# Optimization experiments

Hardware: AMD Instinct MI355X
Metric: run time of the kernel (lower is better)

## Reference

```python
import math
import jax, jax.numpy as jnp
from jax import lax
import numpy as np

D_MODEL = 1024
BATCH = 4
SEQ = 8192
DEPTH = 2
DEC_BATCH = 16
DEC_SEQ = 4096

HEAD_DIM = 64
GW = D_MODEL // 4
N_HEADS = GW // HEAD_DIM
MLA_Q_RANK = D_MODEL // 4
MLA_KV_RANK = D_MODEL // 8
MLA_NOPE_DIM = HEAD_DIM
MLA_ROPE_DIM = HEAD_DIM // 2
MLA_V_DIM = HEAD_DIM
ROPE_BASE = 10000.0
ATTN_BLOCK = 128
GRID_W = 64
NA_KH_MAX = 8
NA_KW = 16
NA_QROWS = 2
NA_QCOL = 16
NA_KCOL = 32
HG_CHUNK = 32
RW_W_RANK = 64
RW_A_RANK = 64
RW_G_RANK = 128
RW_DECAY_SCALE = math.exp(-0.5)
RW_GN_EPS = 64e-5
N_EXPERTS = 16
D_EXPERT = 512
CAPACITY = 2
D_PLE = 256
ALPHA = (2 * DEPTH) ** 0.25
BETA = (8 * DEPTH) ** -0.25
A_COLS = MLA_Q_RANK + MLA_KV_RANK + MLA_ROPE_DIM
B_COLS = 3 * GW
C_COLS = 5 * GW
D_COLS = 3 * GW + 2 * RW_W_RANK + 2 * RW_A_RANK + RW_G_RANK
D_IN = A_COLS + B_COLS + C_COLS + D_COLS
F32 = jnp.float32


def _split(z, widths):
    return jnp.split(z, np.cumsum(widths)[:-1].tolist(), axis=-1)


def _rmsnorm(x, g, eps=1e-6):
    xf = x.astype(F32)
    y = xf * lax.rsqrt(jnp.mean(xf * xf, axis=-1, keepdims=True) + eps)
    return (y * g.astype(F32)).astype(x.dtype)


def _layernorm(x, g, b, eps=1e-5):
    xf = x.astype(F32)
    mu = jnp.mean(xf, axis=-1, keepdims=True)
    var = jnp.mean(jnp.square(xf - mu), axis=-1, keepdims=True)
    return ((xf - mu) * lax.rsqrt(var + eps) * g.astype(F32) + b.astype(F32)).astype(x.dtype)


def _rope(x, cos, sin):
    xf = x.astype(F32)
    x1, x2 = jnp.split(xf, 2, axis=-1)
    return jnp.concatenate([x1 * cos - x2 * sin, x1 * sin + x2 * cos], axis=-1).astype(x.dtype)


def _bidir(fwd, bwd):
    return jnp.stack([fwd, jnp.flip(bwd, axis=1)])


def _merge_dirs(o):
    return o[0] + jnp.flip(o[1], axis=1)


def _heads(t):
    return t.reshape(t.shape[:-1] + (N_HEADS, HEAD_DIM))


def _mla(zA, gq, gkv, wuq, wuk, wuv):
    B, N, _ = zA.shape
    cq, ckv, kr = _split(zA, (MLA_Q_RANK, MLA_KV_RANK, MLA_ROPE_DIM))
    q = (_rmsnorm(cq, gq) @ wuq).reshape(B, N, N_HEADS, MLA_NOPE_DIM + MLA_ROPE_DIM)
    q_nope, q_rope = q[..., :MLA_NOPE_DIM], q[..., MLA_NOPE_DIM:]
    ckv = _rmsnorm(ckv, gkv)
    k_nope = (ckv @ wuk).reshape(B, N, N_HEADS, MLA_NOPE_DIM)
    v = (ckv @ wuv).reshape(B, N, N_HEADS, MLA_V_DIM)
    inv_freq = ROPE_BASE ** (-jnp.arange(0, MLA_ROPE_DIM, 2, dtype=F32) / MLA_ROPE_DIM)
    ang = jnp.arange(N, dtype=F32)[:, None] * inv_freq[None, :]
    cos, sin = jnp.cos(ang), jnp.sin(ang)
    q_rope = _rope(q_rope, cos[:, None, :], sin[:, None, :])
    k_rope = _rope(kr, cos, sin)
    scale = (MLA_NOPE_DIM + MLA_ROPE_DIM) ** -0.5
    nb = N // ATTN_BLOCK
    qn = q_nope.reshape(B, nb, ATTN_BLOCK, N_HEADS, MLA_NOPE_DIM).transpose(1, 0, 2, 3, 4)
    qr = q_rope.reshape(B, nb, ATTN_BLOCK, N_HEADS, MLA_ROPE_DIM).transpose(1, 0, 2, 3, 4)

    def block(args):
        qn_b, qr_b = args
        s = (jnp.einsum('bqhd,bkhd->bhqk', qn_b, k_nope)
             + jnp.einsum('bqhr,bkr->bhqk', qr_b, k_rope)).astype(F32) * scale
        pr = jax.nn.softmax(s, axis=-1).astype(v.dtype)
        return jnp.einsum('bhqk,bkhd->bqhd', pr, v)

    o = lax.map(block, (qn, qr))
    return o.transpose(1, 0, 2, 3, 4).reshape(B, N, N_HEADS * MLA_V_DIM)


def _neighbourhood_attention(zB, bias):
    B, N, _ = zB.shape
    rows = N // GRID_W
    kh = min(NA_KH_MAX, rows)
    kbh = min(kh + NA_QROWS - 1, rows)
    n_rb = rows // NA_QROWS
    n_cb = GRID_W // NA_QCOL
    q, k, v = _split(zB, (GW, GW, GW))
    grid = lambda t: t.reshape(B, rows, GRID_W, N_HEADS, HEAD_DIM)
    q = grid(q * (HEAD_DIM ** -0.5)).reshape(B, rows, n_cb, NA_QCOL, N_HEADS, HEAD_DIM)
    qcol = np.arange(n_cb)[:, None] * NA_QCOL + np.arange(NA_QCOL)[None, :]
    kstart = np.clip(np.arange(n_cb) * NA_QCOL - NA_KW // 2, 0, GRID_W - NA_KCOL)
    kcol = kstart[:, None] + np.arange(NA_KCOL)[None, :]
    k = grid(k)[:, :, kcol]
    v = grid(v)[:, :, kcol]
    cstart = np.clip(qcol - NA_KW // 2, 0, GRID_W - NA_KW)
    col_ok = (kcol[:, None, :] >= cstart[..., None]) & (kcol[:, None, :] < cstart[..., None] + NA_KW)
    dcol = np.clip(kcol[:, None, :] - qcol[..., None] + NA_KW - 1, 0, 2 * NA_KW - 2)

    def row_block(rb):
        qrow = rb * NA_QROWS + jnp.arange(NA_QROWS)
        rstart = jnp.clip(qrow - kh // 2, 0, rows - kh)
        k0 = jnp.clip(rstart[0], 0, rows - kbh)
        krow = k0 + jnp.arange(kbh)
        row_ok = (krow[None, :] >= rstart[:, None]) & (krow[None, :] < rstart[:, None] + kh)
        drow = jnp.clip(krow[None, :] - qrow[:, None] + NA_KH_MAX - 1, 0, 2 * NA_KH_MAX - 2)
        q_b = lax.dynamic_slice_in_dim(q, rb * NA_QROWS, NA_QROWS, axis=1)
        k_b = lax.dynamic_slice_in_dim(k, k0, kbh, axis=1)
        v_b = lax.dynamic_slice_in_dim(v, k0, kbh, axis=1)
        s = jnp.einsum('bicuhd,bjcwhd->bhciujw', q_b, k_b).astype(F32)
        s = s + bias[:, drow[None, :, None, :, None], dcol[:, None, :, None, :]].astype(F32)
        mask = row_ok[None, :, None, :, None] & col_ok[:, None, :, None, :]
        s = jnp.where(mask, s, -jnp.inf)
        pr = jax.nn.softmax(s.reshape(s.shape[:-2] + (kbh * NA_KCOL,)), axis=-1)
        pr = pr.reshape(s.shape).astype(v.dtype)
        return jnp.einsum('bhciujw,bjcwhd->bicuhd', pr, v_b)

    o = lax.map(row_block, jnp.arange(n_rb))
    return o.transpose(1, 0, 2, 3, 4, 5, 6).reshape(B, N, GW)


def _hgrn2(zC, lb, gnorm):
    B, N, _ = zC.shape
    L = HG_CHUNK
    nc = N // L
    zf = zC.astype(F32)
    q, f_fw, f_bw, i_in, g = _split(zf, (GW,) * 5)
    lb = lb.astype(F32)
    f_fw = lb[0] + (1.0 - lb[0]) * jax.nn.sigmoid(f_fw)
    f_bw = lb[1] + (1.0 - lb[1]) * jax.nn.sigmoid(f_bw)

    def chunked(t):
        return _heads(t).reshape(2, B, nc, L, N_HEADS, HEAD_DIM).transpose(2, 0, 1, 4, 3, 5)

    qs = chunked(_bidir(q, q))
    ks = chunked(_bidir(1.0 - f_fw, 1.0 - f_bw))
    vs = chunked(_bidir(i_in, i_in))
    gs = chunked(_bidir(jnp.log(f_fw), jnp.log(f_bw)))
    tri = np.tril(np.ones((L, L), dtype=bool))[:, :, None]

    def step(S, inp):
        qc, kc, vc, gc = inp
        b = jnp.cumsum(gc, axis=-2)
        o_inter = jnp.einsum('zbhtd,zbhdv->zbhtv', qc * jnp.exp(b), S)
        diff = b[..., :, None, :] - b[..., None, :, :]
        dec = jnp.exp(jnp.where(tri, diff, -jnp.inf))
        att = jnp.einsum('zbhtd,zbhsd,zbhtsd->zbhts', qc, kc, dec)
        o = o_inter + jnp.einsum('zbhts,zbhsv->zbhtv', att, vc)
        bl = b[..., -1:, :]
        S = (jnp.exp(bl)[..., 0, :, None] * S
             + jnp.einsum('zbhsd,zbhsv->zbhdv', kc * jnp.exp(bl - b), vc))
        return S, o

    S0 = jnp.zeros((2, B, N_HEADS, HEAD_DIM, HEAD_DIM), F32)
    _, o = lax.scan(step, S0, (qs, ks, vs, gs))
    o = o.transpose(1, 2, 0, 4, 3, 5).reshape(2, B, N, N_HEADS, HEAD_DIM)
    o = _rmsnorm(_merge_dirs(o), gnorm.reshape(N_HEADS, HEAD_DIM)).reshape(B, N, GW)
    return (o * jax.nn.silu(g)).astype(zC.dtype)


def _rwkv7(zD, mu, w0, w_up, a0, a_up, g_up, k_k, k_a, r_k, ln_w, ln_b):
    B, N, _ = zD.shape
    zf = zD.astype(F32)
    mu = mu.astype(F32)
    zp = jnp.pad(zf, ((0, 0), (1, 1), (0, 0)))
    zf = zf + mu[0] * (zp[:, :-2] - zf) + mu[1] * (zp[:, 2:] - zf)
    r, k, v, wdf, wdb, adf, adb, gd = _split(
        zf, (GW, GW, GW, RW_W_RANK, RW_W_RANK, RW_A_RANK, RW_A_RANK, RW_G_RANK))
    w0, w_up, a0, a_up = w0.astype(F32), w_up.astype(F32), a0.astype(F32), a_up.astype(F32)
    dec_f = jnp.exp(-RW_DECAY_SCALE * jax.nn.sigmoid(w0[0] + jnp.tanh(wdf) @ w_up[0]))
    dec_b = jnp.exp(-RW_DECAY_SCALE * jax.nn.sigmoid(w0[1] + jnp.tanh(wdb) @ w_up[1]))
    a_f = jax.nn.sigmoid(a0[0] + adf @ a_up[0])
    a_b = jax.nn.sigmoid(a0[1] + adb @ a_up[1])
    g = jax.nn.sigmoid(gd) @ g_up.astype(F32)
    r, k, v = _heads(r), _heads(k), _heads(v)
    dec_f, dec_b, a_f, a_b = _heads(dec_f), _heads(dec_b), _heads(a_f), _heads(a_b)
    kk = k * k_k.astype(F32).reshape(N_HEADS, HEAD_DIM)
    kk = kk / jnp.maximum(jnp.sqrt(jnp.sum(kk * kk, axis=-1, keepdims=True)), 1e-12)
    ka = k_a.astype(F32).reshape(N_HEADS, HEAD_DIM)
    kt_f = k * (1.0 + (a_f - 1.0) * ka)
    kt_b = k * (1.0 + (a_b - 1.0) * ka)
    tm = lambda t: t.transpose(2, 0, 1, 3, 4)
    xs = (tm(_bidir(r, r)), tm(_bidir(dec_f, dec_b)), tm(_bidir(kk, kk)),
          tm(_bidir(a_f, a_b)), tm(_bidir(kt_f, kt_b)), tm(_bidir(v, v)))

    def step(S, inp):
        r_t, w_t, kk_t, a_t, k_t, v_t = inp
        sa = jnp.einsum('zbhvk,zbhk->zbhv', S, -kk_t)
        S = (S * w_t[..., None, :] + sa[..., :, None] * (kk_t * a_t)[..., None, :]
             + v_t[..., :, None] * k_t[..., None, :])
        return S, jnp.einsum('zbhvk,zbhk->zbhv', S, r_t)

    S0 = jnp.zeros((2, B, N_HEADS, HEAD_DIM, HEAD_DIM), F32)
    _, o = lax.scan(step, S0, xs)
    o = _merge_dirs(o.transpose(1, 2, 0, 3, 4))
    o = _layernorm(o, ln_w.reshape(N_HEADS, HEAD_DIM), ln_b.reshape(N_HEADS, HEAD_DIM), RW_GN_EPS)
    bonus = jnp.sum(r * k * r_k.astype(F32).reshape(N_HEADS, HEAD_DIM), axis=-1, keepdims=True) * v
    return ((o + bonus).reshape(B, N, GW) * g).astype(zD.dtype)


def _expert_choice_ffn(x, w_router, w1, w3, w2):
    B, N, D = x.shape
    T = B * N
    xt = x.reshape(T, D)
    aff = jax.nn.softmax((xt @ w_router).astype(F32), axis=-1)
    cap = CAPACITY * T // N_EXPERTS
    gate, idx = lax.top_k(aff.T, cap)

    def body(y, e_in):
# ... rest of the reference not shown
```

## Files before the change

### kernel.hip

```cpp
#include <hip/hip_runtime.h>
#include <hip/hip_cooperative_groups.h>
#include <cstdio>
#include <cmath>
#include <cstring>
namespace cg = cooperative_groups;

typedef unsigned short u16;
using bf16x8 = __attribute__((ext_vector_type(8))) short;
using f32x4 = __attribute__((ext_vector_type(4))) float;
using f32x16 = __attribute__((ext_vector_type(16))) float;

#define REP_INPROJ 0
#define REP_ATTN 0
#define REP_NA 0
#define REP_SCAN 0
#define REP_MOE1 0
#define REP_MOE2 0
#define REP_SYNC 0
#define REP_MIX 0
#define REP_GEMMS 0
#define DI __device__ __forceinline__
#define NTHR 256
#define T_ALL 98304
#define T_SUB 32768
#define ZLD 3616
#define ZB_OFF 416
#define ZC_OFF 1184
#define ZD_OFF 2464
#define LOG2E 1.4426950408889634f
#define ALPHA_F 1.4142135623730951f

struct Params {
  const float *x_prompt, *x_sample, *p_prompt, *p_sample;
  const float *w_in, *mla_gq, *mla_gkv, *mla_wuq, *mla_wuk, *mla_wuv, *na_bias, *hg_lb, *hg_gnorm;
  const float *rw_mu, *rw_w0, *rw_w_up, *rw_a0, *rw_a_up, *rw_g_up, *rw_kk, *rw_ka, *rw_rk, *rw_ln_w, *rw_ln_b;
  const float *w_out, *ln1_g, *ln1_b, *moe_router, *moe_w1, *moe_w3, *moe_w2, *ln2_g, *ln2_b, *ple_gate, *ple_proj;
  float* out;
  u16 *w_in_t, *wuq_t, *wkv_t, *wup_t, *aup_t, *gup_t, *wout_t, *w13_t, *w2_t, *wg_t, *wp_t;
  float *ropec, *ropes, *lb, *affT, *gate;
  int* idx;
  unsigned* bar;
  int *inv_cnt, *inv_slot;
  u16 *z, *cat, *Q, *Kb, *Vt, *cqn, *ckvn, *S1, *rs, *ks, *vs, *kk, *gD, *dec, *kka, *kt, *oC, *oD;
  float* bonus;
  u16* xb;
  u16* O;
  u16* H;
  double inv_freq[16];
  int pb, pe;
};

typedef __bf16 v2bf_t __attribute__((ext_vector_type(2)));
typedef float v2f_t __attribute__((ext_vector_type(2)));
typedef unsigned u32x4_t __attribute__((ext_vector_type(4)));
DI unsigned pack2(float a, float b) {
  v2f_t f = {a, b};
  v2bf_t h = __builtin_convertvector(f, v2bf_t);
  return __builtin_bit_cast(unsigned, h);
}
DI u16 f2bf(float f) { return (u16)(pack2(f, 0.f) & 0xffffu); }
DI float bf2f(u16 h) { return __uint_as_float(((unsigned)h) << 16); }
DI float blo(unsigned u) { return __uint_as_float(u << 16); }
DI float bhi(unsigned u) { return __uint_as_float(u & 0xffff0000u); }
DI float sigm(float x) { return 1.f / (1.f + __expf(-x)); }
DI float tanh_(float x) { return 1.f - 2.f / (__expf(2.f * x) + 1.f); }
DI float ex2(float x) { return __builtin_amdgcn_exp2f(x); }
DI int clampi(int v, int lo, int hi) { return v < lo ? lo : (v > hi ? hi : v); }
DI int swap23(int x) { return (x & ~12) | ((x & 4) << 1) | ((x & 8) >> 1); }

template <int CTRL> DI float dpp_f(float v) {
  return __int_as_float(__builtin_amdgcn_update_dpp(0, __float_as_int(v), CTRL, 0xF, 0xF, true));
}
DI float reduce16(float v) {
  v += dpp_f<0xB1>(v);
  v += dpp_f<0x4E>(v);
  v += dpp_f<0x141>(v);
  v += dpp_f<0x140>(v);
  return v;
}
DI float wave_sum(float v) {
  v = reduce16(v);
  v += __shfl_xor(v, 16);
  v += __shfl_xor(v, 32);
  return v;
}

struct TileIter {
  int bid, nb, off;
  DI int first(int n) { int f = bid - off; if (f < 0) f += nb; off = (off + n) % nb; return f; }
};

DI bool xcd_tile(int it, int bid, int nb, int MT, int NT, int& mt, int& nt) {
  const int x = bid & 7, slot = bid >> 3, nslots = nb >> 3;
  const int mper = MT >> 3;
  const int i = slot + it * nslots;
  if (i >= mper * NT) return false;
  const int mi = i & 7, rest = i >> 3;
  nt = rest % NT;
  mt = x * mper + (rest / NT) * 8 + mi;
  return true;
}

DI void convT_job(const float* __restrict__ W, int K, int N, int Npad, u16* __restrict__ Wt, int mode, char* lds,
                  TileIter& it, int tid) {
  float(*tile)[65] = (float(*)[65])lds;
  int tk = K >> 6, tn = Npad >> 6;
  int nt = tk * tn;
  for (int t = it.first(nt); t < nt; t += it.nb) {
    int k0 = (t % tk) << 6, n0 = (t / tk) << 6;
#pragma unroll
    for (int i = 0; i < 16; i++) {
      int kl = (tid >> 6) + 4 * i, nl = tid & 63;
      int n = n0 + nl;
      tile[kl][nl] = (n < N) ? W[(size_t)(k0 + kl) * N + n] : 0.f;
    }
    __syncthreads();
    {
      int nl = tid >> 2, ks = (tid & 3) * 16;
      int n = n0 + nl;
      int row = n;
      if (mode == 1) row = (n >> 4) * 32 + (n & 15);
      if (mode == 2) row = (n >> 4) * 32 + 16 + (n & 15);
      unsigned pk[8];
#pragma unroll
      for (int j = 0; j < 8; j++) pk[j] = pack2(tile[ks + 2 * j][nl], tile[ks + 2 * j + 1][nl]);
      uint4* dst = (uint4*)(Wt + (size_t)row * K + k0 + ks);
      dst[0] = make_uint4(pk[0], pk[1], pk[2], pk[3]);
      dst[1] = make_uint4(pk[4], pk[5], pk[6], pk[7]);
    }
    __syncthreads();
  }
}

DI void phase_convert(const Params& p, char* lds, int bid, int nb, int tid) {
  TileIter it{bid, nb, 0};
  for (int l = 0; l < 2; l++) {
    convT_job(p.w_in + (size_t)l * 1024 * 3616, 1024, 3616, 3712, p.w_in_t + (size_t)l * 3712 * 1024, 0, lds, it, tid);
    convT_job(p.mla_wuq + (size_t)l * 256 * 384, 256, 384, 384, p.wuq_t + (size_t)l * 384 * 256, 0, lds, it, tid);
    convT_job(p.mla_wuk + (size_t)l * 128 * 256, 128, 256, 256, p.wkv_t + (size_t)l * 512 * 128, 0, lds, it, tid);
    convT_job(p.mla_wuv + (size_t)l * 128 * 256, 128, 256, 256, p.wkv_t + (size_t)l * 512 * 128 + 256 * 128, 0, lds, it, tid);
    for (int d = 0; d < 2; d++) {
      convT_job(p.rw_w_up + (size_t)(l * 2 + d) * 64 * 256, 64, 256, 256, p.wup_t + (size_t)(l * 2 + d) * 256 * 64, 0, lds, it, tid);
      convT_job(p.rw_a_up + (size_t)(l * 2 + d) * 64 * 256, 64, 256, 256, p.aup_t + (size_t)(l * 2 + d) * 256 * 64, 0, lds, it, tid);
    }
    convT_job(p.rw_g_up + (size_t)l * 128 * 256, 128, 256, 256, p.gup_t + (size_t)l * 256 * 128, 0, lds, it, tid);
    convT_job(p.w_out + (size_t)l * 1024 * 1024, 1024, 1024, 1024, p.wout_t + (size_t)l * 1024 * 1024, 0, lds, it, tid);
    for (int e = 0; e < 16; e++) {
      size_t le = (size_t)(l * 16 + e);
      convT_job(p.moe_w1 + le * 1024 * 512, 1024, 512, 512, p.w13_t + le * 1024 * 1024, 1, lds, it, tid);
      convT_job(p.moe_w3 + le * 1024 * 512, 1024, 512, 512, p.w13_t + le * 1024 * 1024, 2, lds, it, tid);
      convT_job(p.moe_w2 + le * 512 * 1024, 512, 1024, 1024, p.w2_t + le * 1024 * 512, 0, lds, it, tid);
    }
    convT_job(p.ple_gate + (size_t)l * 1024 * 1024, 1024, 1024, 1024, p.wg_t + (size_t)l * 1024 * 1024, 0, lds, it, tid);
    convT_job(p.ple_proj + (size_t)l * 256 * 1024, 256, 1024, 1024, p.wp_t + (size_t)l * 1024 * 256, 0, lds, it, tid);
  }
  int gt = bid * NTHR + tid, ng = nb * NTHR;
  for (size_t i0 = gt; i0 < (size_t)T_ALL * 256; i0 += (size_t)ng * 8) {
    float4 v[8];
#pragma unroll
    for (int u = 0; u < 8; u++) {
      const size_t i = i0 + (size_t)u * ng;
      v[u] = make_float4(0.f, 0.f, 0.f, 0.f);
      if (i < (size_t)T_ALL * 256)
        v[u] = (i < (size_t)32768 * 256) ? ((const float4*)p.x_prompt)[i] : ((const float4*)p.x_sample)[i - (size_t)32768 * 256];
    }
#pragma unroll
    for (int u = 0; u < 8; u++) {
      const size_t i = i0 + (size_t)u * ng;
      if (i < (size_t)T_ALL * 256) ((uint2*)p.xb)[i] = make_uint2(pack2(v[u].x, v[u].y), pack2(v[u].z, v[u].w));
    }
  }
  for (int i = gt; i < 8192 * 16; i += ng) {
    int n = i >> 4, f = i & 15;
    double ifq = 0.0;
#pragma unroll
    for (int j = 0; j < 16; j++) ifq = (f == j) ? p.inv_freq[j] : ifq;
    double rev = (double)n * ifq * 0.15915494309189535;
    double fr = rev - rint(rev);
    float ff = (float)fr;
    p.ropec[i] = __builtin_amdgcn_cosf(ff);
    p.ropes[i] = __builtin_amdgcn_sinf(ff);
  }
  for (int i = gt; i < 512; i += ng) {
    float h0 = p.hg_lb[i], h1 = p.hg_lb[512 + i];
    p.lb[i] = 0.f;
    p.lb[512 + i] = 1.f / (1.f + __expf(h0 - h1));
  }
}

constexpr int G_STAGE = 32768;

template <bool AF32, class RowFn, class Epi>
DI void gemm_tile(RowFn rowfn, const u16* __restrict__ Bt, int K, Epi epi, char* lds, int tid) {
  const int lane = tid & 63, wid = tid >> 6, wr = wid >> 1, wc = wid & 1, fr = lane & 15, fq = lane >> 4;
  f32x4 acc[4][4];
#pragma unroll
  for (int m = 0; m < 4; m++)
#pragma unroll
    for (int n = 0; n < 4; n++) acc[m][n] = f32x4{0.f, 0.f, 0.f, 0.f};

  const int lrow = tid >> 3;
  const int lc = (tid & 7) ^ ((tid >> 4) & 7);
  const float* apf[8];
  const u16* aph[4];
  const u16* bp[4];
  if constexpr (AF32) {
#pragma unroll
    for (int i = 0; i < 8; i++) apf[i] = (const float*)rowfn(i * 16 + (tid >> 4)) + (tid & 15) * 4;
  } else {
#pragma unroll
    for (int i = 0; i < 4; i++) aph[i] = (const u16*)rowfn(lrow + i * 32) + lc * 8;
  }
#pragma unroll
  for (int i = 0; i < 4; i++) bp[i] = Bt + (size_t)(lrow + i * 32) * K + lc * 8;
  const int afoff = (tid >> 4) * 128 + ((((tid & 15) >> 1) ^ ((tid >> 5) & 7)) * 16) + (tid & 1) * 8;

  float4 raf[8];
  auto issue = [&](int buf, int k0) {
    char* A = lds + buf * G_STAGE;
    char* B = A + 16384;
#pragma unroll
    for (int i = 0; i < 4; i++)
      __builtin_amdgcn_global_load_lds((const unsigned*)(bp[i] + k0), (unsigned*)(B + wid * 1024 + i * 4096), 16, 0, 0);
    if constexpr (AF32) {
#pragma unroll
      for (int i = 0; i < 8; i++) raf[i] = *(const float4*)(apf[i] + k0);
    } else {
#pragma unroll
      for (int i = 0; i < 4; i++)
        __builtin_amdgcn_global_load_lds((const unsigned*)(aph[i] + k0), (unsigned*)(A + wid * 1024 + i * 4096), 16, 0, 0);
    }
  };
  auto astore = [&](int buf) {
    if constexpr (AF32) {
      char* A = lds + buf * G_STAGE;
#pragma unroll
      for (int i = 0; i < 8; i++) asm volatile("" : "+v"(raf[i].x), "+v"(raf[i].y), "+v"(raf[i].z), "+v"(raf[i].w));
#pragma unroll
      for (int i = 0; i < 8; i++)
        *(uint2*)(A + afoff + i * 2048) = make_uint2(pack2(raf[i].x, raf[i].y), pack2(raf[i].z, raf[i].w));
    }
  };
  const int abase = (wr * 64 + fr) * 128, bbase = 16384 + (wc * 64 + fr) * 128;
  const int sw0 = ((fq) ^ (fr >> 1)) * 16, sw1 = ((4 + fq) ^ (fr >> 1)) * 16;

  const int nk = K >> 6;
  issue(0, 0);
  astore(0);
  __syncthreads();
  for (int kt = 0; kt < nk; kt++) {
    if (kt + 1 < nk) issue((kt + 1) & 1, (kt + 1) << 6);
    __builtin_amdgcn_sched_barrier(0);
    const char* S = lds + (kt & 1) * G_STAGE;
    bf16x8 af[2][4], bfr[2][4];
#pragma unroll
    for (int kk = 0; kk < 2; kk++) {
      const int sw = kk ? sw1 : sw0;
#pragma unroll
      for (int m = 0; m < 4; m++) af[kk][m] = *(const bf16x8*)(S + abase + m * 2048 + sw);
#pragma unroll
      for (int n = 0; n < 4; n++) bfr[kk][n] = *(const bf16x8*)(S + bbase + n * 2048 + sw);
    }
    __builtin_amdgcn_sched_barrier(0);
#pragma unroll
    for (int kk = 0; kk < 2; kk++)
#pragma unroll
      for (int m = 0; m < 4; m++)
#pragma unroll
        for (int n = 0; n < 4; n++) acc[m][n] = __builtin_amdgcn_mfma_f32_16x16x32_bf16(bfr[kk][n], af[kk][m], acc[m][n], 0, 0, 0);
    __builtin_amdgcn_sched_barrier(0);
    if (kt + 1 < nk) astore((kt + 1) & 1);
    __syncthreads();
  }
  epi(acc, wr * 64 + fr, wc * 64 + fq * 4);
}

#define EPI_LOOP(...)                                    \
  _Pragma("unroll") for (int m = 0; m < 4; m++)          \
  _Pragma("unroll") for (int n = 0; n < 4; n++) {        \
    const int row = rbase + m * 16;                      \
    const int col = cbase + n * 16;                      \
    const f32x4 v = acc[m][n];                           \
    __VA_ARGS__                                          \
  }

DI void st_bf4(u16* dst, f32x4 v) { *(uint2*)dst = make_uint2(pack2(v[0], v[1]), pack2(v[2], v[3])); }

DI const float* xin_row(const Params& p, int l, int tg) {
  if (l == 0) return tg < 32768 ? p.x_prompt + (size_t)tg * 1024 : p.x_sample + (size_t)(tg - 32768) * 1024;
  return p.out + (size_t)tg * 1024;
}

DI void phase_inproj(const Params& p, int l, int tok0, char* lds, int bid, int nb, int tid) {
  const int NT = 29, MT = T_SUB / 128;
  for (int it = 0;; it++) {
    int nt, mt;
    if (!xcd_tile(it, bid, nb, MT, NT, mt, nt)) break;
    int m0 = mt * 128, n0 = nt * 128;
    auto rowfn = [&](int r) -> const void* { return p.xb + (size_t)(tok0 + m0 + r) * 1024; };
    u16* z = p.z;
    auto epi = [&](f32x4(&acc)[4][4], int rbase, int cbase) {
      EPI_LOOP({
        int c = n0 + col;
        if (c < ZLD) st_bf4(z + (size_t)(m0 + row) * ZLD + c, v);
      })
    };
    gemm_tile<false>(rowfn, p.w_in_t + ((size_t)l * 3712 + n0) * 1024, 1024, epi, lds, tid);
  }
}

struct PrepIn {
  uint2 cq;
  unsigned ckv;
  u16 kr1, kr2;
  float rc, rsn;
  uint4 f;
  uint2 cur[3], prv[3], nxt[3];
  u16 sc[6], sp[6], sn[6];
};
DI void prep_load(PrepIn& in, const Params& p, int t, int N, int lane) {
  const int l15 = lane & 15, c4 = lane * 4;
  const u16* zr = p.z + (size_t)t * ZLD;
  const int n = t & (N - 1);
  const bool hp = n > 0, hn = n < N - 1;
  const u16* zd = zr + ZD_OFF;
  const u16* zdp = zd - (hp ? ZLD : 0);
  const u16* zdn = zd + (hn ? ZLD : 0);
  in.cq = *(const uint2*)(zr + c4);
  in.ckv = *(const unsigned*)(zr + 256 + lane * 2);
  in.kr1 = zr[384 + l15];
  in.kr2 = zr[400 + l15];
  in.rc = p.ropec[n * 16 + l15];
  in.rsn = p.ropes[n * 16 + l15];
  in.f = *(const uint4*)(zr + ZC_OFF + 256 + lane * 8);
#pragma unroll
  for (int part = 0; part < 3; part++) {
    in.cur[part] = *(const uint2*)(zd + part * 256 + c4);
    in.prv[part] = *(const uint2*)(zdp + part * 256 + c4);
    in.nxt[part] = *(const uint2*)(zdn + part * 256 + c4);
  }
#pragma unroll
  for (int i = 0; i < 6; i++) {
    in.sc[i] = zd[768 + lane + 64 * i];
    in.sp[i] = zdp[768 + lane + 64 * i];
    in.sn[i] = zdn[768 + lane + 64 * i];
  }
}

DI void phase_prep(const Params& p, int l, int N, int bid, int nb, int tid) {
  const int lane = tid & 63, wv = tid >> 6, l15 = lane & 15, c4 = lane * 4;
  float gqv[4], gkvv[2], lbv[8], m0[12], m1[12], m0s[6], m1s[6], kkc[4], rkc[4];
  {
    const float* mu0 = p.rw_mu + (size_t)l * 2 * 1152;
    const float* mu1 = mu0 + 1152;
#pragma unroll
    for (int j = 0; j < 4; j++) {
      gqv[j] = p.mla_gq[l * 256 + c4 + j];
      kkc[j] = p.rw_kk[l * 256 + c4 + j];
      rkc[j] = p.rw_rk[l * 256 + c4 + j];
    }
    gkvv[0] = p.mla_gkv[l * 128 + lane * 2];
    gkvv[1] = p.mla_gkv[l * 128 + lane * 2 + 1];
#pragma unroll
    for (int j = 0; j < 8; j++) lbv[j] = p.lb[l * 512 + lane * 8 + j];
#pragma unroll
    for (int part = 0; part < 3; part++)
#pragma unroll
      for (int j = 0; j < 4; j++) {
        m0[part * 4 + j] = mu0[part * 256 + c4 + j];
        m1[part * 4 + j] = mu1[part * 256 + c4 + j];
      }
#pragma unroll
    for (int i = 0; i < 6; i++) {
      m0s[i] = mu0[768 + lane + 64 * i];
      m1s[i] = mu1[768 + lane + 64 * i];
    }
  }
  PrepIn in, inn;
  {
    const int t0 = bid * 4 + wv;
    if (t0 < T_SUB) prep_load(in, p, t0, N, lane);
  }
  for (int t = bid * 4 + wv; t < T_SUB; t += nb * 4) {
    u16* zr = p.z + (size_t)t * ZLD;
    const int n = t & (N - 1);
    const bool hp = n > 0, hn = n < N - 1;
    {
      const int tn = t + nb * 4;
      if (tn < T_SUB) prep_load(inn, p, tn, N, lane);
      else inn = in;
    }
    const uint2 raw_cq = in.cq;
    const unsigned raw_ckv = in.ckv;
    const u16 kr1 = in.kr1, kr2 = in.kr2;
    const float rc = in.rc, rsn = in.rsn;
    uint4* fptr = (uint4*)(zr + ZC_OFF + 256 + lane * 8);
    const uint4 raw_f = in.f;
    uint2 cur[3], prv[3], nxt[3];
    u16 sc[6], sp[6], sn[6];
#pragma unroll
    for (int part = 0; part < 3; part++) { cur[part] = in.cur[part]; prv[part] = in.prv[part]; nxt[part] = in.nxt[part]; }
#pragma unroll
    for (int i = 0; i < 6; i++) { sc[i] = in.sc[i]; sp[i] = in.sp[i]; sn[i] = in.sn[i]; }
    {
      float v0 = blo(raw_cq.x), v1 = bhi(raw_cq.x), v2 = blo(raw_cq.y), v3 = bhi(raw_cq.y);
      float ss = wave_sum(v0 * v0 + v1 * v1 + v2 * v2 + v3 * v3);
      float ri = rsqrtf(ss * (1.f / 256.f) + 1e-6f);
      *(uint2*)(p.cqn + (size_t)t * 256 + c4) =
          make_uint2(pack2(v0 * ri * gqv[0], v1 * ri * gqv[1]), pack2(v2 * ri * gqv[2], v3 * ri * gqv[3]));
    }
    {
      float v0 = blo(raw_ckv), v1 = bhi(raw_ckv);
      float ss = wave_sum(v0 * v0 + v1 * v1);
      float ri = rsqrtf(ss * (1.f / 128.f) + 1e-6f);
      *(unsigned*)(p.ckvn + (size_t)t * 128 + lane * 2) = pack2(v0 * ri * gkvv[0], v1 * ri * gkvv[1]);
    }
    if (lane < 16) {
      float x1 = bf2f(kr1), x2 = bf2f(kr2);
      u16 k1 = f2bf(x1 * rc - x2 * rsn), k2 = f2bf(x1 * rsn + x2 * rc);
      u16* kb = p.Kb + (size_t)t * 384;
#pragma unroll
      for (int h = 0; h < 4; h++) {
        kb[h * 96 + 64 + lane] = k1;
        kb[h * 96 + 80 + lane] = k2;
      }
    }
    {
      unsigned w[4] = {raw_f.x, raw_f.y, raw_f.z, raw_f.w};
#pragma unroll
      for (int j = 0; j < 4; j++) {
        float a = blo(w[j]), bq = bhi(w[j]);
        float la = lbv[2 * j], lb2 = lbv[2 * j + 1];
        a = la + (1.f - la) * sigm(a);
        bq = lb2 + (1.f - lb2) * sigm(bq);
        w[j] = pack2(a, bq);
      }
      *fptr = make_uint4(w[0], w[1], w[2], w[3]);
    }
    {
      float rr[4], kx[4], vx[4];
#pragma unroll
      for (int part = 0; part < 3; part++) {
        float cz[4] = {blo(cur[part].x), bhi(cur[part].x), blo(cur[part].y), bhi(cur[part].y)};
        float pz[4] = {blo(prv[part].x), bhi(prv[part].x), blo(prv[part].y), bhi(prv[part].y)};
        float nz[4] = {blo(nxt[part].x), bhi(nxt[part].x), blo(nxt[part].y), bhi(nxt[part].y)};
#pragma unroll
        for (int j = 0; j < 4; j++) {
          float pzz = hp ? pz[j] : 0.f, nzz = hn ? nz[j] : 0.f;
          float o = cz[j] + m0[part * 4 + j] * (pzz - cz[j]) + m1[part * 4 + j] * (nzz - cz[j]);
          if (part == 0) rr[j] = o;
          if (part == 1) kx[j] = o;
          if (part == 2) vx[j] = o;
        }
      }
      *(uint2*)(p.rs + (size_t)t * 256 + c4) = make_uint2(pack2(rr[0], rr[1]), pack2(rr[2], rr[3]));
      *(uint2*)(p.ks + (size_t)t * 256 + c4) = make_uint2(pack2(kx[0], kx[1]), pack2(kx[2], kx[3]));
      *(uint2*)(p.vs + (size_t)t * 256 + c4) = make_uint2(pack2(vx[0], vx[1]), pack2(vx[2], vx[3]));
      float kq[4], ss = 0.f, bo = 0.f;
#pragma unroll
      for (int j = 0; j < 4; j++) {
        kq[j] = kx[j] * kkc[j];
        ss += kq[j] * kq[j];
        bo += rr[j] * kx[j] * rkc[j];
      }
      ss = reduce16(ss);
      bo = reduce16(bo);
      float inv = 1.f / fmaxf(sqrtf(ss), 1e-12f);
      *(uint2*)(p.kk + (size_t)t * 256 + c4) = make_uint2(pack2(kq[0] * inv, kq[1] * inv), pack2(kq[2] * inv, kq[3] * inv));
      if (l15 == 0) p.bonus[(size_t)t * 4 + (lane >> 4)] = bo;
#pragma unroll
      for (int i = 0; i < 6; i++) {
        float cz = bf2f(sc[i]);
        float pz = hp ? bf2f(sp[i]) : 0.f;
        float nz = hn ? bf2f(sn[i]) : 0.f;
        float o = cz + m0s[i] * (pz - cz) + m1s[i] * (nz - cz);
        if (i < 2) o = tanh_(o);
        else if (i >= 4) o = sigm(o);
        p.S1[(size_t)t * 384 + lane + 64 * i] = f2bf(o);
      }
    }
    in = inn;
  }
}

DI void phase_smallgemm(const Params& p, int l, int B, int N, char* lds, int bid, int nb, int tid) {
  TileIter it{bid, nb, 0};
  const int MT = T_SUB / 128;
  {
    const int NT = 3;
    for (int itx = 0;; itx++) {
      int nt, mt;
      if (!xcd_tile(itx, bid, nb, MT, NT, mt, nt)) break;
      int m0 = mt * 128, n0 = nt * 128;
      auto rowfn = [&](int r) -> const void* { return p.cqn + (size_t)(m0 + r) * 256; };
      u16* Q = p.Q;
      auto epi = [&](f32x4(&acc)[4][4], int rbase, int cbase) {
        const float SC = 0.10206207261596577f * LOG2E;
        EPI_LOOP({ st_bf4(Q + (size_t)(m0 + row) * 384 + n0 + col, v * SC); })
      };
      gemm_tile<false>(rowfn, p.wuq_t + ((size_t)l * 384 + n0) * 256, 256, epi, lds, tid);
    }
  }
  {
    const int NT = 4;
    for (int itx = 0;; itx++) {
      int nt, mt;
      if (!xcd_tile(itx, bid, nb, MT, NT, mt, nt)) break;
      int m0 = mt * 128, n0 = nt * 128;
      auto rowfn = [&](int r) -> const void* { return p.ckvn + (size_t)(m0 + r) * 128; };
      u16* Kb = p.Kb;
      u16* Vt = p.Vt;
      auto epi = [&](f32x4(&acc)[4][4], int rbase, int cbase) {
        EPI_LOOP({
          int c = n0 + col;
          int tk = m0 + row;
          if (c < 256) {
            int h = c >> 6, d = c & 63;
            st_bf4(Kb + (size_t)tk * 384 + h * 96 + d, v);
          } else {
            int cc = c - 256;
            int b = tk / N, nn = tk - b * N;
            u16* dst = Vt + ((size_t)(b * 256 + cc)) * N + nn;
            dst[0] = f2bf(v[0]);
            dst[(size_t)N] = f2bf(v[1]);
            dst[(size_t)2 * N] = f2bf(v[2]);
            dst[(size_t)3 * N] = f2bf(v[3]);
          }
        })
      };
      gemm_tile<false>(rowfn, p.wkv_t + ((size_t)l * 512 + n0) * 128, 128, epi, lds, tid);
    }
  }
  for (int d = 0; d < 2; d++) {
    const int NT = 2;
    for (int itx = 0;; itx++) {
      int nt, mt;
      if (!xcd_tile(itx, bid, nb, MT, NT, mt, nt)) break;
      int m0 = mt * 128, n0 = nt * 128;
      auto rowfn = [&](int r) -> const void* { return p.S1 + (size_t)(m0 + r) * 384 + d * 64; };
      u16* dst = p.dec + (size_t)d * T_SUB * 256;
      const float* w0 = p.rw_w0 + (l * 2 + d) * 256;
      auto epi = [&](f32x4(&acc)[4][4], int rbase, int cbase) {
        EPI_LOOP({
          f32x4 o;
          for (int j = 0; j < 4; j++) o[j] = __expf(-0.6065306597126334f * sigm(w0[n0 + col + j] + v[j]));
          st_bf4(dst + (size_t)(m0 + row) * 256 + n0 + col, o);
        })
      };
      gemm_tile<false>(rowfn, p.wup_t + ((size_t)(l * 2 + d) * 256 + n0) * 64, 64, epi, lds, tid);
    }
  }
  for (int d = 0; d < 2; d++) {
    const int NT = 2;
    for (int itx = 0;; itx++) {
      int nt, mt;
      if (!xcd_tile(itx, bid, nb, MT, NT, mt, nt)) break;
      int m0 = mt * 128, n0 = nt * 128;
      auto rowfn = [&](int r) -> const void* { return p.S1 + (size_t)(m0 + r) * 384 + 128 + d * 64; };
      u16* dka = p.kka + (size_t)d * T_SUB * 256;
      u16* dkt = p.kt + (size_t)d * T_SUB * 256;
      const float* a0 = p.rw_a0 + (l * 2 + d) * 256;
      const float* ka = p.rw_ka + l * 256;
      const u16* kkp = p.kk;
      const u16* ksp = p.ks;
      auto epi = [&](f32x4(&acc)[4][4], int rbase, int cbase) {
        EPI_LOOP({
          size_t o = (size_t)(m0 + row) * 256 + n0 + col;
          uint2 kkr = *(const uint2*)(kkp + o);
          uint2 ksr = *(const uint2*)(ksp + o);
          float kkv[4] = {blo(kkr.x), bhi(kkr.x), blo(kkr.y), bhi(kkr.y)};
          float ksv[4] = {blo(ksr.x), bhi(ksr.x), blo(ksr.y), bhi(ksr.y)};
          f32x4 o1, o2;
          for (int j = 0; j < 4; j++) {
            float a = sigm(a0[n0 + col + j] + v[j]);
            o1[j] = kkv[j] * a;
// ... 1217 lines not shown
```

Before: 14.65 ms.

## Deepen GEMM main loop prefetch to two stages with explicit waitcnt scheduling

For the bf16-A GEMM path, the main loop now issues async global-to-LDS loads two k-tiles ahead. It uses explicit vmcnt/lgkmcnt waits and raw s_barrier in place of __syncthreads. LDS fragments are read with inline ds_read_b128 asm, and the next tile is issued into the just-consumed buffer after a barrier, so memory latency overlaps the MFMA work. The f32-A path also moves its prefetch issue after the LDS reads. The hand-written waitcnt counts depend on issue() producing exactly the assumed number of loads, so a mismatch could cause races.

```diff
diff --git a/kernel.hip b/kernel.hip
--- a/kernel.hip
+++ b/kernel.hip
@@ -245,32 +245,70 @@
   const int sw0 = ((fq) ^ (fr >> 1)) * 16, sw1 = ((4 + fq) ^ (fr >> 1)) * 16;
 
   const int nk = K >> 6;
-  issue(0, 0);
-  astore(0);
-  __syncthreads();
-  for (int kt = 0; kt < nk; kt++) {
-    if (kt + 1 < nk) issue((kt + 1) & 1, (kt + 1) << 6);
-    __builtin_amdgcn_sched_barrier(0);
-    const char* S = lds + (kt & 1) * G_STAGE;
-    bf16x8 af[2][4], bfr[2][4];
-#pragma unroll
-    for (int kk = 0; kk < 2; kk++) {
-      const int sw = kk ? sw1 : sw0;
-#pragma unroll
-      for (int m = 0; m < 4; m++) af[kk][m] = *(const bf16x8*)(S + abase + m * 2048 + sw);
-#pragma unroll
-      for (int n = 0; n < 4; n++) bfr[kk][n] = *(const bf16x8*)(S + bbase + n * 2048 + sw);
-    }
-    __builtin_amdgcn_sched_barrier(0);
-#pragma unroll
-    for (int kk = 0; kk < 2; kk++)
-#pragma unroll
-      for (int m = 0; m < 4; m++)
-#pragma unroll
-        for (int n = 0; n < 4; n++) acc[m][n] = __builtin_amdgcn_mfma_f32_16x16x32_bf16(bfr[kk][n], af[kk][m], acc[m][n], 0, 0, 0);
-    __builtin_amdgcn_sched_barrier(0);
-    if (kt + 1 < nk) astore((kt + 1) & 1);
+  if constexpr (AF32) {
+    issue(0, 0);
+    astore(0);
     __syncthreads();
+    for (int kt = 0; kt < nk; kt++) {
+      const char* S = lds + (kt & 1) * G_STAGE;
+      bf16x8 af[2][4], bfr[2][4];
+#pragma unroll
+      for (int kk = 0; kk < 2; kk++) {
+        const int sw = kk ? sw1 : sw0;
+#pragma unroll
+        for (int m = 0; m < 4; m++) af[kk][m] = *(const bf16x8*)(S + abase + m * 2048 + sw);
+#pragma unroll
+        for (int n = 0; n < 4; n++) bfr[kk][n] = *(const bf16x8*)(S + bbase + n * 2048 + sw);
+      }
+      __builtin_amdgcn_sched_barrier(0);
+      if (kt + 1 < nk) issue((kt + 1) & 1, (kt + 1) << 6);
+      __builtin_amdgcn_sched_barrier(0);
+#pragma unroll
+      for (int kk = 0; kk < 2; kk++)
+#pragma unroll
+        for (int m = 0; m < 4; m++)
+#pragma unroll
+          for (int n = 0; n < 4; n++) acc[m][n] = __builtin_amdgcn_mfma_f32_16x16x32_bf16(bfr[kk][n], af[kk][m], acc[m][n], 0, 0, 0);
+      __builtin_amdgcn_sched_barrier(0);
+      if (kt + 1 < nk) astore((kt + 1) & 1);
+      __syncthreads();
+    }
+  } else {
+    const unsigned lds0 = (unsigned)(size_t)(__attribute__((address_space(3))) char*)lds;
+    const unsigned aA0 = lds0 + abase + sw0, aA1 = lds0 + abase + sw1, aB0 = lds0 + bbase + sw0, aB1 = lds0 + bbase + sw1;
+#define G_DSR(dst, addr, off) asm volatile("ds_read_b128 %0, %1 offset:%2" : "=v"(dst) : "v"(addr), "n"(off))
+    issue(0, 0);
+    if (nk > 1) issue(1, 64);
+    for (int kt = 0; kt < nk; kt++) {
+      if (kt + 1 < nk) asm volatile("s_waitcnt vmcnt(8)" ::: "memory");
+      else asm volatile("s_waitcnt vmcnt(0)" ::: "memory");
+      __builtin_amdgcn_s_barrier();
+      const unsigned so = (kt & 1) * G_STAGE;
+      const unsigned pA0 = aA0 + so, pA1 = aA1 + so, pB0 = aB0 + so, pB1 = aB1 + so;
+      bf16x8 a00, a01, a02, a03, a10, a11, a12, a13, b00, b01, b02, b03, b10, b11, b12, b13;
+      G_DSR(a00, pA0, 0); G_DSR(a01, pA0, 2048); G_DSR(a02, pA0, 4096); G_DSR(a03, pA0, 6144);
+      G_DSR(b00, pB0, 0); G_DSR(b01, pB0, 2048); G_DSR(b02, pB0, 4096); G_DSR(b03, pB0, 6144);
+      G_DSR(a10, pA1, 0); G_DSR(a11, pA1, 2048); G_DSR(a12, pA1, 4096); G_DSR(a13, pA1, 6144);
+      G_DSR(b10, pB1, 0); G_DSR(b11, pB1, 2048); G_DSR(b12, pB1, 4096); G_DSR(b13, pB1, 6144);
+      asm volatile("s_waitcnt lgkmcnt(0)" : "+v"(a00), "+v"(a01), "+v"(a02), "+v"(a03), "+v"(b00), "+v"(b01), "+v"(b02), "+v"(b03));
+      asm volatile("" : "+v"(a10), "+v"(a11), "+v"(a12), "+v"(a13), "+v"(b10), "+v"(b11), "+v"(b12), "+v"(b13));
+      __builtin_amdgcn_s_barrier();
+      if (kt + 2 < nk) issue(kt & 1, (kt + 2) << 6);
+      __builtin_amdgcn_sched_barrier(0);
+      {
+        const bf16x8 af0[4] = {a00, a01, a02, a03}, af1[4] = {a10, a11, a12, a13};
+        const bf16x8 bf0[4] = {b00, b01, b02, b03}, bf1[4] = {b10, b11, b12, b13};
+#pragma unroll
+        for (int m = 0; m < 4; m++)
+#pragma unroll
+          for (int n = 0; n < 4; n++) acc[m][n] = __builtin_amdgcn_mfma_f32_16x16x32_bf16(bf0[n], af0[m], acc[m][n], 0, 0, 0);
+#pragma unroll
+        for (int m = 0; m < 4; m++)
+#pragma unroll
+          for (int n = 0; n < 4; n++) acc[m][n] = __builtin_amdgcn_mfma_f32_16x16x32_bf16(bf1[n], af1[m], acc[m][n], 0, 0, 0);
+      }
+      __builtin_amdgcn_sched_barrier(0);
+    }
   }
   epi(acc, wr * 64 + fr, wc * 64 + fq * 4);
 }
```

Measured after the change: 14.10 ms. -3.8%, faster.
